# Performance work log

Hardware: AMD Instinct MI355X
Metric: run time of the kernel (lower is better)

The kernel has to match this reference:

```python
"""Hybrid bidirectional encoder trunk: 4 layers of parallel head groups (Hymba-style).

Each layer has two sub-layers, both adaLN-modulated by a per-sequence vector c:
  1) token mixing: RMSNorm -> adaLN shift/scale -> ONE combined input projection whose
     columns are partitioned into three head groups:
       A. Fourier channel groups (FNet): Re(2-D DFT over (positions, group channels)),
          then a per-group linear map,
       B. bidirectional RG-LRU (Griffin recurrent block): centred width-4 depthwise conv,
          one real-gated linear recurrence per direction (separate gates / decay), summed,
          multiplied by a GeLU gate branch,
       C. 2-D neighbourhood attention over the (ROWS x GRID_W) token grid with clamped
          min(8,ROWS) x 16 windows and a learned per-head relative position bias,
     outputs concatenated over head groups -> ONE output projection -> adaLN gate -> residual.
  2) channel mixing: RMSNorm -> adaLN shift/scale -> SwiGLU FFN -> adaLN gate -> residual.
Final RMSNorm.

Inputs: x (BATCH, SEQ, D_MODEL), c (BATCH, D_MODEL), per-layer parameters stacked on a
leading DEPTH axis. Output: (BATCH, SEQ, D_MODEL).
"""
import jax, jax.numpy as jnp
from jax import lax

D_MODEL = 1024
BATCH = 16
SEQ = 4096
DEPTH = 4

HEAD_DIM = 64
GRID_W = 64
D_FOURIER = D_MODEL // 4
D_LRU = 3 * D_MODEL // 8
D_NA = D_MODEL - D_FOURIER - D_LRU
D_MIX = D_FOURIER + D_LRU + D_NA
N_FOURIER_GROUPS = D_FOURIER // HEAD_DIM
N_LRU_HEADS = D_LRU // HEAD_DIM
N_NA_HEADS = D_NA // HEAD_DIM
D_IN = D_FOURIER + 2 * D_LRU + 3 * D_NA
CONV_W = 4
CONV_PAD_LEFT = 2
CONV_PAD_RIGHT = CONV_W - 1 - CONV_PAD_LEFT
LRU_C = 8.0
NA_KH = 8
NA_KW = 16
D_FF = -(-(8 * D_MODEL) // (3 * 256)) * 256
N_MOD = 6
EPS = 1e-6


def rms_norm(x, g):
    xf = x.astype(jnp.float32)
    y = xf * lax.rsqrt(jnp.mean(xf * xf, axis=-1, keepdims=True) + EPS)
    return (y * g.astype(jnp.float32)).astype(x.dtype)


def modulate(h, shift, scale):
    return h * (1 + scale[:, None, :]) + shift[:, None, :]


def fourier_mix(u, w_map):
    B, S, _ = u.shape
    ug = u.astype(jnp.float32).reshape(B, S, N_FOURIER_GROUPS, HEAD_DIM)
    f = jnp.real(jnp.fft.fft2(ug, axes=(1, 3), norm="ortho")).astype(u.dtype)
    y = jnp.einsum('bsgd,gde->bsge', f, w_map)
    return y.reshape(B, S, D_FOURIER)


def centred_depthwise_conv(u, w, b):
    S = u.shape[1]
    up = jnp.pad(u, ((0, 0), (CONV_PAD_LEFT, CONV_PAD_RIGHT), (0, 0)))
    y = sum(w[k] * up[:, k:k + S, :] for k in range(CONV_W))
    return y + b


def _linear_recurrence_combine(left, right):
    a_l, b_l = left
    a_r, b_r = right
    return a_l * a_r, a_r * b_l + b_r


def rg_lru_direction(u, w_a, b_a, w_x, b_x, lam, reverse):
    B, S, _ = u.shape
    uh = u.reshape(B, S, N_LRU_HEADS, HEAD_DIM)
    ra = jnp.einsum('bshd,hde->bshe', uh, w_a).reshape(B, S, D_LRU) + b_a
    rx = jnp.einsum('bshd,hde->bshe', uh, w_x).reshape(B, S, D_LRU) + b_x
    r = jax.nn.sigmoid(ra.astype(jnp.float32))
    i = jax.nn.sigmoid(rx.astype(jnp.float32))
    log_a = -LRU_C * r * jax.nn.softplus(-lam.astype(jnp.float32))
    a = jnp.exp(log_a)
    bterm = jnp.sqrt(-jnp.expm1(2.0 * log_a)) * (i * u.astype(jnp.float32))
    _, h = lax.associative_scan(_linear_recurrence_combine, (a, bterm), axis=1, reverse=reverse)
    return h


def neighbourhood_attention(q, k, v, rpb):
    B, S, H, dh = q.shape
    rows = S // GRID_W
    kh = min(NA_KH, rows)
    kw = NA_KW
    qg = q.reshape(B, rows, GRID_W, H, dh) * (HEAD_DIM ** -0.5)
    kg = k.reshape(B, rows, GRID_W, H, dh)
    vg = v.reshape(B, rows, GRID_W, H, dh)
    row_start = jnp.clip(jnp.arange(rows) - kh // 2, 0, rows - kh)
    cols = jnp.arange(GRID_W)
    col_start = jnp.clip(cols - kw // 2, 0, GRID_W - kw)
    col_idx = col_start[:, None] + jnp.arange(kw)[None, :]
    dc = col_idx - cols[:, None] + (NA_KW - 1)
    bias_c = rpb[:, :, dc]

    def one_row(r):
        rs = row_start[r]
        k_band = lax.dynamic_slice_in_dim(kg, rs, kh, axis=1)
        v_band = lax.dynamic_slice_in_dim(vg, rs, kh, axis=1)
        k_win = k_band[:, :, col_idx]
        v_win = v_band[:, :, col_idx]
        q_row = lax.dynamic_index_in_dim(qg, r, axis=1, keepdims=False)
        s = jnp.einsum('bqhd,brqkhd->bhqrk', q_row, k_win)
        dr = rs + jnp.arange(kh) - r + (NA_KH - 1)
        bias = jnp.transpose(bias_c[:, dr], (0, 2, 1, 3))
        s = s.astype(jnp.float32) + bias.astype(jnp.float32)
        p = jax.nn.softmax(s.reshape(B, H, GRID_W, kh * kw), axis=-1)
        p = p.reshape(B, H, GRID_W, kh, kw).astype(v.dtype)
        return jnp.einsum('bhqrk,brqkhd->bqhd', p, v_win)

    out = lax.map(one_row, jnp.arange(rows, dtype=jnp.int32))
    return jnp.transpose(out, (1, 0, 2, 3, 4)).reshape(B, S, H * dh)


def setup_inputs(seed: int = 0) -> dict:
    key = jax.random.key(seed)
    ks = jax.random.split(key, 24)
    f32 = jnp.float32

    def nrm(k, shape, scale):
        return jax.random.normal(k, shape, f32) * scale

    u = jax.random.uniform(ks[12], (DEPTH, 2, D_LRU), f32, minval=0.9, maxval=0.999)
    s = u ** (1.0 / LRU_C)
    lam = jnp.log(s) - jnp.log1p(-s)
    return {
        "x": nrm(ks[0], (BATCH, SEQ, D_MODEL), 1.0),
        "c": nrm(ks[1], (BATCH, D_MODEL), 1.0),
        "w_ada": nrm(ks[2], (DEPTH, D_MODEL, N_MOD * D_MODEL), 0.5 * D_MODEL ** -0.5),
        "b_ada": nrm(ks[3], (DEPTH, N_MOD * D_MODEL), 0.02),
        "g_mix": 1.0 + nrm(ks[4], (DEPTH, D_MODEL), 0.02),
        "g_ffn": 1.0 + nrm(ks[5], (DEPTH, D_MODEL), 0.02),
        "w_in": nrm(ks[6], (DEPTH, D_MODEL, D_IN), D_MODEL ** -0.5),
        "w_fourier": nrm(ks[7], (DEPTH, N_FOURIER_GROUPS, HEAD_DIM, HEAD_DIM), HEAD_DIM ** -0.5),
        "conv_w": nrm(ks[8], (DEPTH, CONV_W, D_LRU), 0.5),
        "conv_b": nrm(ks[9], (DEPTH, D_LRU), 0.02),
        "lru_w_a": nrm(ks[10], (DEPTH, 2, N_LRU_HEADS, HEAD_DIM, HEAD_DIM), HEAD_DIM ** -0.5),
        "lru_b_a": nrm(ks[11], (DEPTH, 2, D_LRU), 0.02),
        "lru_w_x": nrm(ks[13], (DEPTH, 2, N_LRU_HEADS, HEAD_DIM, HEAD_DIM), HEAD_DIM ** -0.5),
        "lru_b_x": nrm(ks[14], (DEPTH, 2, D_LRU), 0.02),
        "lru_lambda": lam,
        "na_rpb": nrm(ks[15], (DEPTH, N_NA_HEADS, 2 * NA_KH - 1, 2 * NA_KW - 1), 0.1),
        "w_out": nrm(ks[16], (DEPTH, D_MIX, D_MODEL), D_MIX ** -0.5),
        "w_ffn_gate": nrm(ks[17], (DEPTH, D_MODEL, D_FF), D_MODEL ** -0.5),
        "w_ffn_up": nrm(ks[18], (DEPTH, D_MODEL, D_FF), D_MODEL ** -0.5),
        "w_ffn_down": nrm(ks[19], (DEPTH, D_FF, D_MODEL), D_FF ** -0.5),
        "g_final": 1.0 + nrm(ks[20], (D_MODEL,), 0.02),
    }


def reference(x, c, w_ada, b_ada, g_mix, g_ffn, w_in, w_fourier, conv_w, conv_b,
              lru_w_a, lru_b_a, lru_w_x, lru_b_x, lru_lambda, na_rpb, w_out,
              w_ffn_gate, w_ffn_up, w_ffn_down, g_final):
    B, S, _ = x.shape
    c_act = jax.nn.silu(c)
    o1 = D_FOURIER
    o2 = o1 + D_LRU
    o3 = o2 + D_LRU
    o4 = o3 + D_NA
    o5 = o4 + D_NA
    for l in range(DEPTH):
        mod = c_act @ w_ada[l] + b_ada[l]
        sh1, sc1, gt1, sh2, sc2, gt2 = jnp.split(mod, N_MOD, axis=-1)

        h = modulate(rms_norm(x, g_mix[l]), sh1, sc1)
        p = h @ w_in[l]
        p_f, p_x, p_g = p[..., :o1], p[..., o1:o2], p[..., o2:o3]
        q = p[..., o3:o4].reshape(B, S, N_NA_HEADS, HEAD_DIM)
        k = p[..., o4:o5].reshape(B, S, N_NA_HEADS, HEAD_DIM)
        v = p[..., o5:].reshape(B, S, N_NA_HEADS, HEAD_DIM)

        y_f = fourier_mix(p_f, w_fourier[l])

        u = centred_depthwise_conv(p_x, conv_w[l], conv_b[l])
        h_fwd = rg_lru_direction(u, lru_w_a[l, 0], lru_b_a[l, 0], lru_w_x[l, 0],
                                 lru_b_x[l, 0], lru_lambda[l, 0], reverse=False)
        h_bwd = rg_lru_direction(u, lru_w_a[l, 1], lru_b_a[l, 1], lru_w_x[l, 1],
                                 lru_b_x[l, 1], lru_lambda[l, 1], reverse=True)
        y_l = jax.nn.gelu(p_g) * (h_fwd + h_bwd).astype(p_g.dtype)

        y_n = neighbourhood_attention(q, k, v, na_rpb[l])

        y = jnp.concatenate([y_f, y_l, y_n], axis=-1) @ w_out[l]
        x = x + gt1[:, None, :] * y

        h = modulate(rms_norm(x, g_ffn[l]), sh2, sc2)
        f = (jax.nn.silu(h @ w_ffn_gate[l]) * (h @ w_ffn_up[l])) @ w_ffn_down[l]
        x = x + gt2[:, None, :] * f
    return rms_norm(x, g_final)
```

## Files before the change

kernel.hip:

```cpp
#include <hip/hip_runtime.h>
#include <hip/hip_cooperative_groups.h>
#include <cstdio>
#include <cstdint>
namespace cg = cooperative_groups;
namespace pg8 {
#define PG8_LAS __attribute__((address_space(3)))
typedef unsigned short bf16_t;
typedef short bf16x8 __attribute__((ext_vector_type(8)));
typedef float f32x4 __attribute__((ext_vector_type(4)));
typedef unsigned u32x4 __attribute__((ext_vector_type(4)));
typedef unsigned u32x2 __attribute__((ext_vector_type(2)));
constexpr int BM = 256, BK = 64, HALF = 128, HTB = HALF * BK * 2  , STAGE_BYTES = 8 * HTB, NXCD = 8, WGM = 8;

__host__ __device__ __forceinline__ int lds_byte(int r, int c) { const int st = (r >> 4) * 2 + (c >> 5), rr = r & 15, cc = c & 31, ob = rr * 64 + cc * 2; return st * 1024 + (ob ^ (((ob >> 9) & 1) << 5)); }
__host__ __device__ __forceinline__ void stage_rc(int b, int& R, int& C) { const int st = b / 1024, sb = b % 1024, swz = sb ^ (((sb >> 9) & 1) << 5); R = (st >> 1) * 16 + swz / 64; C = (st & 1) * 32 + (swz % 64) / 2; }
__host__ __device__ __forceinline__ int perm32(int rho) { const int n = rho >> 4, i = rho & 15; return 8 * (i >> 2) + 4 * n + (i & 3); }

struct Unit { int pm, pn; };
struct Gemm { const bf16_t* A; const bf16_t* Bt; int M, N, K; };

struct StaticOrder {
    int nM, nN, nwg, G, c;
    __host__ __device__ void init(int M, int N, int G_, int c_) { nM = M / BM; nN = N / BM; nwg = nM * nN; G = G_; c = c_; }
    __host__ __device__ bool next(int i, Unit& u) const {
// ... 400 lines not shown
            const f32x4 gv = *(const f32x4*)(g + col), sc = *(const f32x4*)(modl + b * 6144 + sc_off + col), sh = *(const f32x4*)(modl + b * 6144 + sh_off + col);
            const f32x4 y = v[j] * rstd * gv * (sc + 1.0f) + sh;
            for (int q = 0; q < 4; ++q) DBG_CHK(dbg, y[q], 0);
            o8[64 * j] = pk4(y); }
    }
}
__device__ __forceinline__ void phase_final_norm(const bf16* xb, float* out, const float* g, int wave, int lane, int G) {
    const int gw = blockIdx.x * NWAVES + wave, NGW = G * NWAVES;
    for (int m = gw; m < T; m += NGW) {
        const u32x4* xr = (const u32x4*)(xb + (size_t)m * DM) + lane;
        f32x4 v[2][2]; float ss = 0.f;
#pragma unroll
        for (int j = 0; j < 2; ++j) { const u32x4 w = xr[64 * j];
            v[j][0] = (f32x4){bflo(w.x), bfhi(w.x), bflo(w.y), bfhi(w.y)}; v[j][1] = (f32x4){bflo(w.z), bfhi(w.z), bflo(w.w), bfhi(w.w)};
#pragma unroll
            for (int n = 0; n < 2; ++n) ss += (v[j][n][0] * v[j][n][0] + v[j][n][1] * v[j][n][1]) + (v[j][n][2] * v[j][n][2] + v[j][n][3] * v[j][n][3]); }
        const float rstd = rsqrtf(wave_sum(ss) * (1.0f / DM) + 1e-6f);
        float* orow = out + (size_t)m * DM + 8 * lane;
#pragma unroll
        for (int j = 0; j < 2; ++j)
#pragma unroll
            for (int n = 0; n < 2; ++n) { const f32x4 gv = *(const f32x4*)(g + 8 * lane + 512 * j + 4 * n); *(f32x4*)(orow + 512 * j + 4 * n) = v[j][n] * rstd * gv; }
    }
}
__device__ __forceinline__ void phase_xt0(const float* xin, const float* g, const float* modl, int sc_off, bf16* H, float* SS, int wave, int lane, int G) {
    const int gw = blockIdx.x * NWAVES + wave, NGW = G * NWAVES;
    for (int m = gw; m < T; m += NGW) {
        const int b = m >> 12;
        const f32x4* xr = (const f32x4*)(xin + (size_t)m * DM) + lane;
        u32x2* o8 = (u32x2*)(H + (size_t)m * DM) + lane;
        float ss = 0.f;
#pragma unroll
        for (int j = 0; j < 4; ++j) { const f32x4 v = xr[64 * j]; ss += (v[0] * v[0] + v[1] * v[1]) + (v[2] * v[2] + v[3] * v[3]);
            const int col = 4 * lane + 256 * j;
            const f32x4 gv = *(const f32x4*)(g + col), sc = *(const f32x4*)(modl + b * 6144 + sc_off + col);
            o8[64 * j] = pk4(v * gv * (sc + 1.0f)); }
        ss = wave_sum(ss);
        if (lane < 16) SS[(size_t)m * 16 + lane] = (lane == 0) ? ss : 0.f;
    }
}
__device__ __forceinline__ void phase_bias(unsigned char* ws, int wave, int lane, int G) {
    const int gw = blockIdx.x * NWAVES + wave, NGW = G * NWAVES, fr = lane & 15, fq = lane >> 4;
    constexpr int TIN = DINP / 16, TGU = 5632 / 16, PER_L = TIN + TGU;
    for (int it = gw; it < DEPTH * PER_L; it += NGW) {
        const int l = it / PER_L; int r = it % PER_L; const bool gu = r >= TIN; if (gu) r -= TIN;
        const bf16* Wt = gu ? (const bf16*)(ws + WS_WGU) + (size_t)l * 5632 * DM : (const bf16*)(ws + WS_WIN) + (size_t)l * DINP * DM;
        const float* sh = (const float*)(ws + WS_MOD) + (size_t)l * NBATCH * 6144 + (gu ? 3072 : 0) + (size_t)fr * 6144 + 8 * fq;
        const bf16* wp = Wt + (size_t)(16 * r + fr) * DM + 8 * fq;
        f32x4 acc = (f32x4){0.f, 0.f, 0.f, 0.f};
#pragma unroll 4
        for (int ks = 0; ks < 32; ++ks) { const bf16x8 wf = *(const bf16x8*)(wp + 32 * ks);
            const f32x4 s0 = *(const f32x4*)(sh + 32 * ks), s1 = *(const f32x4*)(sh + 32 * ks + 4);
            u32x4 sw; sw.x = pk2(s0[0], s0[1]); sw.y = pk2(s0[2], s0[3]); sw.z = pk2(s1[0], s1[1]); sw.w = pk2(s1[2], s1[3]);
            acc = mfma16(wf, __builtin_bit_cast(bf16x8, sw), acc); }
        float* dst = gu ? (float*)(ws + WS_BGU) + ((size_t)l * NBATCH + fr) * 5632 : (float*)(ws + WS_BIN) + ((size_t)l * NBATCH + fr) * DINP;
        *(f32x4*)(dst + 16 * r + 4 * fq) = acc;
    }
}

constexpr int F_C = 0, F_S = 9216, F_NS = 18432, F_T0 = 27648, F_T1 = 36864, F_T2 = 46080, F_T3 = 55296, F_W = 64512;
__device__ __forceinline__ void build_dft_tables(LAS unsigned char* lds, int tid) {
    for (int i = tid; i < 4096; i += NTHR) { const int r = i >> 6, c = i & 63, m = (r * c) & 63; const float ang = (float)m * (1.0f / 32.0f);
        const float cs = cospif(ang), sn = sinpif(ang);
        const unsigned pc = pk2(cs, sn), pn = pk2(-sn, 0.f);
        *(LAS bf16*)(lds + F_C + r * 144 + c * 2) = (bf16)(pc & 0xffffu);
        *(LAS bf16*)(lds + F_S + r * 144 + c * 2) = (bf16)(pc >> 16);
        *(LAS bf16*)(lds + F_NS + r * 144 + c * 2) = (bf16)(pn & 0xffffu); }
}
__device__ __forceinline__ u32x4 fourier1_load(const bf16* P, int item, int tid) {
    const int s2 = item & 63, bg = item >> 6, g = bg & 3, b = bg >> 2, s1 = tid >> 3, c8 = tid & 7;
    return *(const u32x4*)(P + (size_t)(b * SEQ + 64 * s1 + s2) * DINP + 64 * g + 8 * c8);
}
__device__ __forceinline__ void fourier1_item(LAS unsigned char* lds, u32x4 vpre, bf16* Z2, int item, int tid, int wave, int lane, unsigned* dbg) {
    const int s2 = item & 63, bg = item >> 6, g = bg & 3, b = bg >> 2, fr = lane & 15, fq = lane >> 4;
    { const int s1 = tid >> 3, c8 = tid & 7; *(LAS u32x4*)(lds + F_T0 + s1 * 144 + c8 * 16) = vpre; }
    LDS_BARRIER();
    const int ib = wave >> 1;
    { const bf16x8 x0 = LDS_FRAG(lds + F_T0 + (16 * ib + fr) * 144 + fq * 16), x1 = LDS_FRAG(lds + F_T0 + (16 * ib + fr) * 144 + fq * 16 + 64);
#pragma unroll
      for (int jj = 0; jj < 2; ++jj) { const int jb = 2 * (wave & 1) + jj, off = (16 * jb + fr) * 144 + fq * 16;
          const bf16x8 c0 = LDS_FRAG(lds + F_C + off), c1 = LDS_FRAG(lds + F_C + off + 64), n0 = LDS_FRAG(lds + F_NS + off), n1 = LDS_FRAG(lds + F_NS + off + 64);
          f32x4 aA = mfma16(x0, c0, (f32x4){0.f, 0.f, 0.f, 0.f}); aA = mfma16(x1, c1, aA);
          f32x4 aB = mfma16(x0, n0, (f32x4){0.f, 0.f, 0.f, 0.f}); aB = mfma16(x1, n1, aB);
          for (int q = 0; q < 4; ++q) { DBG2(dbg, aA[q], 1); DBG2(dbg, aB[q], 1); }
          const int so = (16 * jb + fr) * 144 + (16 * ib + 4 * fq) * 2;
          *(LAS u32x2*)(lds + F_T2 + so) = pk4(aA); *(LAS u32x2*)(lds + F_T3 + so) = pk4(aB); } }
    LDS_BARRIER();
    { const int ao = (16 * ib + fr) * 144 + fq * 16;
      const bf16x8 a0 = LDS_FRAG(lds + F_T2 + ao), a1 = LDS_FRAG(lds + F_T2 + ao + 64), b0 = LDS_FRAG(lds + F_T3 + ao), b1 = LDS_FRAG(lds + F_T3 + ao + 64);
#pragma unroll
      for (int jj = 0; jj < 2; ++jj) { const int jb = 2 * (wave & 1) + jj, off = (16 * jb + fr) * 144 + fq * 16;
          const bf16x8 c0 = LDS_FRAG(lds + F_C + off), c1 = LDS_FRAG(lds + F_C + off + 64), s0 = LDS_FRAG(lds + F_S + off), s1 = LDS_FRAG(lds + F_S + off + 64),
                       n0 = LDS_FRAG(lds + F_NS + off), n1 = LDS_FRAG(lds + F_NS + off + 64);
          f32x4 zr = mfma16(a0, c0, (f32x4){0.f, 0.f, 0.f, 0.f}); zr = mfma16(a1, c1, zr); zr = mfma16(b0, s0, zr); zr = mfma16(b1, s1, zr);
          f32x4 zi = mfma16(b0, c0, (f32x4){0.f, 0.f, 0.f, 0.f}); zi = mfma16(b1, c1, zi); zi = mfma16(a0, n0, zi); zi = mfma16(a1, n1, zi);
          for (int q = 0; q < 4; ++q) { DBG2(dbg, zr[q], 2); DBG2(dbg, zi[q], 2); }
          const int k1 = 16 * jb + fr; const float ang = (float)(s2 * k1) * (1.0f / 2048.0f); const float ct = cospif(ang), st = sinpif(ang);
          const f32x4 wr_ = zr * ct + zi * st, wi_ = zi * ct - zr * st;
          for (int q = 0; q < 4; ++q) { DBG2(dbg, wr_[q], 3); DBG2(dbg, wi_[q], 3); }
          bf16* dst = Z2 + ((size_t)((bg * 64 + k1) * 64 + s2)) * 128 + 16 * ib + 4 * fq;
          *(u32x2*)dst = pk4(wr_); *(u32x2*)(dst + 64) = pk4(wi_); } }
}
struct F2Pre { u32x4 re, im, w; };
__device__ __forceinline__ F2Pre fourier2_load(const bf16* Z2, const bf16* WFl, int item, int tid) {
    const int g = (item >> 6) & 3, s2 = tid >> 3, c8 = tid & 7;
    const bf16* src = Z2 + ((size_t)(item * 64 + s2)) * 128 + 8 * c8;
    F2Pre p; p.re = *(const u32x4*)src; p.im = *(const u32x4*)(src + 64); p.w = *(const u32x4*)(WFl + g * 4096 + s2 * 64 + 8 * c8); return p;
}
__device__ __forceinline__ void fourier2_item(LAS unsigned char* lds, const F2Pre pre, bf16* Y, int item, int tid, int wave, int lane, unsigned* dbg) {
    const int k1 = item & 63, bg = item >> 6, g = bg & 3, b = bg >> 2, fr = lane & 15, fq = lane >> 4;
    { const int s2 = tid >> 3, c8 = tid & 7;
      *(LAS u32x4*)(lds + F_T0 + s2 * 144 + c8 * 16) = pre.re; *(LAS u32x4*)(lds + F_T1 + s2 * 144 + c8 * 16) = pre.im; *(LAS u32x4*)(lds + F_W + s2 * 144 + c8 * 16) = pre.w; }
    LDS_BARRIER();
    const int ib = wave >> 1;
    { const int xo = (16 * ib + fr) * 144 + fq * 16;
      const bf16x8 r0 = LDS_FRAG(lds + F_T0 + xo), r1 = LDS_FRAG(lds + F_T0 + xo + 64), i0 = LDS_FRAG(lds + F_T1 + xo), i1 = LDS_FRAG(lds + F_T1 + xo + 64);
#pragma unroll
      for (int jj = 0; jj < 2; ++jj) { const int jb = 2 * (wave & 1) + jj, off = (16 * jb + fr) * 144 + fq * 16;
          const bf16x8 w0 = LDS_FRAG(lds + F_W + off), w1 = LDS_FRAG(lds + F_W + off + 64);
          f32x4 qr = mfma16(r0, w0, (f32x4){0.f, 0.f, 0.f, 0.f}); qr = mfma16(r1, w1, qr);
          f32x4 qi = mfma16(i0, w0, (f32x4){0.f, 0.f, 0.f, 0.f}); qi = mfma16(i1, w1, qi);
          for (int q = 0; q < 4; ++q) { DBG2(dbg, qr[q], 5); DBG2(dbg, qi[q], 5); }
          const int so = (16 * jb + fr) * 144 + (16 * ib + 4 * fq) * 2;
          *(LAS u32x2*)(lds + F_T2 + so) = pk4(qr); *(LAS u32x2*)(lds + F_T3 + so) = pk4(qi); } }
    LDS_BARRIER();
    { const int ao = (16 * ib + fr) * 144 + fq * 16;
      const bf16x8 a0 = LDS_FRAG(lds + F_T2 + ao), a1 = LDS_FRAG(lds + F_T2 + ao + 64), b0 = LDS_FRAG(lds + F_T3 + ao), b1 = LDS_FRAG(lds + F_T3 + ao + 64);
#pragma unroll
      for (int jj = 0; jj < 2; ++jj) { const int jb = 2 * (wave & 1) + jj, off = (16 * jb + fr) * 144 + fq * 16;
          const bf16x8 c0 = LDS_FRAG(lds + F_C + off), c1 = LDS_FRAG(lds + F_C + off + 64), s0 = LDS_FRAG(lds + F_S + off), s1 = LDS_FRAG(lds + F_S + off + 64);
          f32x4 x = mfma16(a0, c0, (f32x4){0.f, 0.f, 0.f, 0.f}); x = mfma16(a1, c1, x); x = mfma16(b0, s0, x); x = mfma16(b1, s1, x);
          const int k2 = 16 * jb + fr;
          for (int q = 0; q < 8; ++q) { DBG2(dbg, bflo((unsigned)(unsigned short)c0[q]), 0); DBG2(dbg, bflo((unsigned)(unsigned short)c1[q]), 0); DBG2(dbg, bflo((unsigned)(unsigned short)s0[q]), 1); DBG2(dbg, bflo((unsigned)(unsigned short)s1[q]), 1);
              DBG2(dbg, bflo((unsigned)(unsigned short)a0[q]), 2); DBG2(dbg, bflo((unsigned)(unsigned short)a1[q]), 2); DBG2(dbg, bflo((unsigned)(unsigned short)b0[q]), 3); DBG2(dbg, bflo((unsigned)(unsigned short)b1[q]), 3); }
          for (int q = 0; q < 4; ++q) DBG2(dbg, x[q], 4);
          *(u32x2*)(Y + (size_t)(b * SEQ + k1 + 64 * k2) * DM + 64 * g + 16 * ib + 4 * fq) = pk4(x * (1.0f / 512.0f)); } }
}

constexpr int L_UB = 0, L_UF = 9216, L_AB = 26624, L_ARR = 17408, L_SEG = 96256;
struct LruPtrs { const bf16* P; const bf16* WL; const float *cw, *cb, *ba, *bx, *lam; float* car; const float* hin; bf16* Y; unsigned* dbg; };
__device__ __forceinline__ float one_minus_exp(float w) {
    const float ser = -w * (1.0f + w * (0.5f + w * (0.16666667f + w * 0.041666668f)));
    return (w > -0.03f) ? ser : 1.0f - __expf(w);
}
template <int PASS> __device__ __forceinline__ void lru_phase(LAS unsigned char* lds, const LruPtrs& q, int l, int tid, int wave, int lane, int G) {
    constexpr int NIT = NBATCH * 64 * 6;
    const int fr = lane & 15, fq = lane >> 4;
    const int ct = tid >> 3, c8 = tid & 7;
    const int gdir = wave >> 2, geb = wave & 3;
    const int e0 = 16 * geb + 4 * fq;
    float cw[4][8], cbv[8];
    bf16x8 wa0, wa1, wx0, wx1; f32x4 ba, bx, sp;
    int hcur = -1;
    u32x4 pxn[4]; u32x4 pgn; float hinn = 0.f;
    const int per_blk = (NIT + G - 1) / G;
    int it = blockIdx.x * per_blk; const int it_end = min(it + per_blk, NIT);
    auto issue = [&](int item) {
        const int h = item >> 10, br = item & 1023, r = br & 63, b = br >> 6;
        const int ch0 = 64 * h + 8 * c8;
#pragma unroll
        for (int k = 0; k < 4; ++k) { const int s = 64 * r + ct + k - 2; const int sc = min(max(s, 0), SEQ - 1);
            pxn[k] = *(const u32x4*)(q.P + (size_t)(b * SEQ + sc) * DINP + 256 + ch0); }
        if (PASS == 2) { pgn = *(const u32x4*)(q.P + (size_t)(b * SEQ + 64 * r + ct) * DINP + 640 + ch0);
            hinn = q.hin[((b * 64 + r) * 2 + (wave >> 2)) * DLRU + 64 * h + lane]; }
    };
    if (it < it_end) issue(it);
    for (; it < it_end; ++it) {
        const int h = it >> 10, br = it & 1023, r = br & 63, b = br >> 6;
        const int t0 = b * SEQ + 64 * r;
        if (h != hcur) { hcur = h;
            const int ch0 = 64 * h + 8 * c8;
#pragma unroll
            for (int k = 0; k < 4; ++k) { const f32x4 w0 = *(const f32x4*)(q.cw + (l * 4 + k) * DLRU + ch0), w1 = *(const f32x4*)(q.cw + (l * 4 + k) * DLRU + ch0 + 4);
                cw[k][0] = w0[0]; cw[k][1] = w0[1]; cw[k][2] = w0[2]; cw[k][3] = w0[3]; cw[k][4] = w1[0]; cw[k][5] = w1[1]; cw[k][6] = w1[2]; cw[k][7] = w1[3]; }
            { const f32x4 c0 = *(const f32x4*)(q.cb + l * DLRU + ch0), c1 = *(const f32x4*)(q.cb + l * DLRU + ch0 + 4);
              cbv[0] = c0[0]; cbv[1] = c0[1]; cbv[2] = c0[2]; cbv[3] = c0[3]; cbv[4] = c1[0]; cbv[5] = c1[1]; cbv[6] = c1[2]; cbv[7] = c1[3]; }
            const bf16* Wa = q.WL + (size_t)((((l * 2 + gdir) * 2 + 0) * 6) + h) * 4096 + (16 * geb + fr) * 64 + 8 * fq;
            const bf16* Wx = q.WL + (size_t)((((l * 2 + gdir) * 2 + 1) * 6) + h) * 4096 + (16 * geb + fr) * 64 + 8 * fq;
            wa0 = *(const bf16x8*)Wa; wa1 = *(const bf16x8*)(Wa + 32); wx0 = *(const bf16x8*)Wx; wx1 = *(const bf16x8*)(Wx + 32);
            const int chg = (l * 2 + gdir) * DLRU + 64 * h + e0;
            ba = *(const f32x4*)(q.ba + chg) * -1.4426950408889634f; bx = *(const f32x4*)(q.bx + chg) * -1.4426950408889634f;
            const f32x4 lam = *(const f32x4*)(q.lam + chg);
#pragma unroll
            for (int j = 0; j < 4; ++j) sp[j] = -8.0f * 1.4426950408889634f * log1pf(expf(-lam[j])); }
        { float u[8];
#pragma unroll
          for (int j = 0; j < 8; ++j) u[j] = cbv[j];
#pragma unroll
          for (int k = 0; k < 4; ++k) { const int sq = 64 * r + ct + k - 2; const bool inb = (sq >= 0) && (sq < SEQ);
              u32x4 raw = pxn[k]; if (!inb) raw = (u32x4){0u, 0u, 0u, 0u};
              u[0] += cw[k][0] * bflo(raw.x); u[1] += cw[k][1] * bfhi(raw.x); u[2] += cw[k][2] * bflo(raw.y); u[3] += cw[k][3] * bfhi(raw.y);
              u[4] += cw[k][4] * bflo(raw.z); u[5] += cw[k][5] * bfhi(raw.z); u[6] += cw[k][6] * bflo(raw.w); u[7] += cw[k][7] * bfhi(raw.w); }
          u32x4 pb; pb.x = pk2(u[0], u[1]); pb.y = pk2(u[2], u[3]); pb.z = pk2(u[4], u[5]); pb.w = pk2(u[6], u[7]);
          *(LAS u32x4*)(lds + L_UB + ct * 144 + c8 * 16) = pb;
          *(LAS f32x4*)(lds + L_UF + (ct * 68 + 8 * c8) * 4) = (f32x4){u[0], u[1], u[2], u[3]};
          *(LAS f32x4*)(lds + L_UF + (ct * 68 + 8 * c8 + 4) * 4) = (f32x4){u[4], u[5], u[6], u[7]}; }
        const u32x4 graw = pgn; const float hin_cur = hinn;
        if (it + 1 < it_end) issue(it + 1);
        LDS_BARRIER();
        { LAS unsigned char* Aa = lds + L_AB + gdir * 2 * L_ARR; LAS unsigned char* Bb = Aa + L_ARR;
#pragma unroll
          for (int tb = 0; tb < 4; ++tb) { const int t = 16 * tb + fr;
              const bf16x8 u0 = LDS_FRAG(lds + L_UB + t * 144 + fq * 16), u1 = LDS_FRAG(lds + L_UB + t * 144 + fq * 16 + 64);
              f32x4 ga = mfma16(wa0, u0, (f32x4){0.f, 0.f, 0.f, 0.f}); ga = mfma16(wa1, u1, ga);
              f32x4 gx = mfma16(wx0, u0, (f32x4){0.f, 0.f, 0.f, 0.f}); gx = mfma16(wx1, u1, gx);
              const f32x4 uf = *(const LAS f32x4*)(lds + L_UF + (t * 68 + e0) * 4);
              f32x4 av, bv;
#pragma unroll
              for (int j = 0; j < 4; ++j) {
                  const float d1 = 1.0f + __builtin_amdgcn_exp2f(fminf(ga[j] + ba[j], 30.0f)), d2 = 1.0f + __builtin_amdgcn_exp2f(fminf(gx[j] + bx[j], 30.0f));
                  const float rc = __builtin_amdgcn_rcpf(d1 * d2), rg = rc * d2, ig = rc * d1;
                  const float aa = __builtin_amdgcn_exp2f(rg * sp[j]);
                  av[j] = aa; bv[j] = __builtin_amdgcn_sqrtf(fmaf(-aa, aa, 1.0f)) * (ig * uf[j]); }
              *(LAS f32x4*)(Aa + (t * 68 + e0) * 4) = av; *(LAS f32x4*)(Bb + (t * 68 + e0) * 4) = bv; } }
        LDS_BARRIER();
        { const int dir = wave >> 2, seg = wave & 3, e = lane;
          const LAS float* ap = (const LAS float*)(lds + L_AB + dir * 2 * L_ARR) + (16 * seg) * 68 + e;
          LAS float* bp = (LAS float*)(lds + L_AB + dir * 2 * L_ARR + L_ARR) + (16 * seg) * 68 + e;
          float av[16], bv[16];
#pragma unroll
          for (int i = 0; i < 16; ++i) { av[i] = ap[i * 68]; bv[i] = bp[i * 68]; }
          float Pm = 1.f, H = 0.f;
          if (dir == 0) {
#pragma unroll
              for (int i = 0; i < 16; ++i) { H = av[i] * H + bv[i]; Pm *= av[i]; } }
          else {
#pragma unroll
              for (int i = 15; i >= 0; --i) { H = av[i] * H + bv[i]; Pm *= av[i]; } }
          typedef float f32x2v __attribute__((ext_vector_type(2)));
          LAS f32x2v* sg = (LAS f32x2v*)(lds + L_SEG);
          sg[(dir * 4 + seg) * 64 + e] = (f32x2v){Pm, H};
          LDS_BARRIER();
          if (PASS == 1) {
              if (seg == 0) { float Pc = 1.f, Hc = 0.f;
#pragma unroll
                  for (int s = 0; s < 4; ++s) { const f32x2v ph = sg[(dir * 4 + (dir == 0 ? s : 3 - s)) * 64 + e]; Hc = ph.x * Hc + ph.y; Pc *= ph.x; }
                  *(float2*)(q.car + 2 * (size_t)(((b * 64 + r) * 2 + dir) * DLRU + 64 * h + e)) = make_float2(Pc, Hc); }
          } else {
              float Hc = hin_cur;
#pragma unroll
              for (int s = 0; s < 3; ++s) { const int sidx = (dir == 0) ? s : 3 - s; const bool use = (dir == 0) ? (s < seg) : (sidx > seg);
                  const f32x2v ph = sg[(dir * 4 + sidx) * 64 + e]; if (use) Hc = ph.x * Hc + ph.y; }
              if (dir == 0) {
#pragma unroll
                  for (int i = 0; i < 16; ++i) { Hc = av[i] * Hc + bv[i]; bp[i * 68] = Hc; } }
              else {
#pragma unroll
                  for (int i = 15; i >= 0; --i) { Hc = av[i] * Hc + bv[i]; bp[i * 68] = Hc; } }
          } }
        if (PASS == 2) {
            LDS_BARRIER();
            const size_t tok = (size_t)(t0 + ct);
            const LAS float* B0 = (const LAS float*)(lds + L_AB + L_ARR) + ct * 68 + 8 * c8; const LAS float* B1 = (const LAS float*)(lds + L_AB + 3 * L_ARR) + ct * 68 + 8 * c8;
            const f32x4 h0 = *(const LAS f32x4*)B0 + *(const LAS f32x4*)B1, h1 = *(const LAS f32x4*)(B0 + 4) + *(const LAS f32x4*)(B1 + 4);
            float gv[8] = {bflo(graw.x), bfhi(graw.x), bflo(graw.y), bfhi(graw.y), bflo(graw.z), bfhi(graw.z), bflo(graw.w), bfhi(graw.w)};
            float hs[8] = {h0[0], h0[1], h0[2], h0[3], h1[0], h1[1], h1[2], h1[3]}, y[8];
#pragma unroll
            for (int j = 0; j < 8; ++j) { const float x = gv[j], z = 0.7978845608028654f * (x + 0.044715f * x * x * x); y[j] = x * sigmoidf_(2.0f * z) * hs[j]; }
            u32x4 o; o.x = pk2(y[0], y[1]); o.y = pk2(y[2], y[3]); o.z = pk2(y[4], y[5]); o.w = pk2(y[6], y[7]);
            *(u32x4*)(q.Y + tok * DM + 256 + 64 * h + 8 * c8) = o;
        }
        LDS_BARRIER();
    }
}
__device__ __forceinline__ void lru_carry_scan(const float* car, float* hin, int tid) {
    const int gt = blockIdx.x * NTHR + tid;
    if (gt < NBATCH * 2 * DLRU) { const int ch = gt % DLRU, dir = (gt / DLRU) & 1, b = gt / (2 * DLRU);
        typedef float f32x2c __attribute__((ext_vector_type(2)));
        float H = 0.f;
#pragma unroll 1
        for (int rb = 0; rb < 4; ++rb) {
            f32x2c pe[16];
#pragma unroll
            for (int k = 0; k < 16; ++k) { const int r = (dir == 0) ? (16 * rb + k) : (63 - 16 * rb - k);
                pe[k] = *(const f32x2c*)(car + 2 * (size_t)(((b * 64 + r) * 2 + dir) * DLRU + ch)); }
            __builtin_amdgcn_sched_barrier(0);
#pragma unroll
            for (int k = 0; k < 16; ++k) { const int r = (dir == 0) ? (16 * rb + k) : (63 - 16 * rb - k);
                hin[((b * 64 + r) * 2 + dir) * DLRU + ch] = H; H = pe[k].x * H + pe[k].y; }
            __builtin_amdgcn_sched_barrier(0); } }
}

constexpr int N_K = 0, N_V = 73728, N_VS = 584, N_RPB = 148480;
constexpr float LOG2E = 1.4426950408889634f;
__device__ __forceinline__ void na_store_row(LAS unsigned char* lds, int slot, int col, int ch, u32x4 kraw, u32x4 vraw) {
    const int key = slot * 64 + col;
    *(LAS u32x4*)(lds + N_K + key * 128 + ((ch ^ (key & 7)) << 4)) = kraw;
    LAS bf16* vt = (LAS bf16*)(lds + N_V) + (8 * ch) * N_VS + key;
    vt[0 * N_VS] = (bf16)(vraw.x & 0xffffu); vt[1 * N_VS] = (bf16)(vraw.x >> 16); vt[2 * N_VS] = (bf16)(vraw.y & 0xffffu); vt[3 * N_VS] = (bf16)(vraw.y >> 16);
    vt[4 * N_VS] = (bf16)(vraw.z & 0xffffu); vt[5 * N_VS] = (bf16)(vraw.z >> 16); vt[6 * N_VS] = (bf16)(vraw.w & 0xffffu); vt[7 * N_VS] = (bf16)(vraw.w >> 16);
}
__device__ __forceinline__ void na_phase(LAS unsigned char* lds, const bf16* P, const float* rpb, bf16* Y, int tid, int wave, int lane, int G) {
    const int fr = lane & 15, fq = lane >> 4;
    const int rsel = wave >> 2, qb = wave & 3;
    const int kstart = min(max(16 * qb - 8, 0), 32);
    const int c = 16 * qb + fr, cs = min(max(c - 8, 0), 48);
    float madd[2][4]; int dcc[2][4];
#pragma unroll
    for (int t = 0; t < 2; ++t)
#pragma unroll
        for (int j = 0; j < 4; ++j) { const int kc = kstart + 16 * t + 4 * fq + j; madd[t][j] = (kc >= cs && kc < cs + 16) ? 0.0f : -1e30f; dcc[t][j] = min(max(kc - c + 15, 0), 30); }
    const int lcol = tid >> 3, lch = tid & 7;
    const LAS float* rl = (const LAS float*)(lds + N_RPB);
    for (int run = blockIdx.x; run < NBATCH * 6 * 8; run += G) {
        const int bh = run >> 3, kq = run & 7, h = bh % 6, b = bh / 6;
        const bf16* Pb = P + (size_t)b * SEQ * DINP + 64 * h;
        LDS_BARRIER();
        { const int bl0 = min(max(8 * kq - 4, 0), 56);
          u32x4 kk[9], vv[9];
#pragma unroll
          for (int i = 0; i < 9; ++i) { const bf16* src = Pb + (size_t)((bl0 + i) * 64 + lcol) * DINP + 8 * lch;
              kk[i] = *(const u32x4*)(src + 1408); vv[i] = *(const u32x4*)(src + 1792); }
          __builtin_amdgcn_sched_barrier(0);
#pragma unroll
          for (int i = 0; i < 9; ++i) na_store_row(lds, (bl0 + i) % 9, lcol, lch, kk[i], vv[i]);
          if (tid < 465) ((LAS float*)(lds + N_RPB))[tid] = rpb[h * 465 + tid] * LOG2E; }
        bf16x8 qn0, qn1;
        { const bf16* qp = Pb + (size_t)((8 * kq + rsel) * 64 + c) * DINP + 1024 + 8 * fq; qn0 = *(const bf16x8*)qp; qn1 = *(const bf16x8*)(qp + 32); }
        LDS_BARRIER();
#pragma unroll 1
        for (int i = 0; i < 4; ++i) {
            const int r0 = 8 * kq + 2 * i, band_lo = min(max(r0 - 4, 0), 56);
            const bool more = i < 3; const int bln = min(max(r0 - 2, 0), 56); const bool shift = more && (bln != band_lo);
            const bf16x8 q0 = qn0, q1 = qn1;
            u32x4 kpre[2], vpre[2];
            if (more) { const bf16* qp = Pb + (size_t)((r0 + 2 + rsel) * 64 + c) * DINP + 1024 + 8 * fq; qn0 = *(const bf16x8*)qp; qn1 = *(const bf16x8*)(qp + 32); }
#pragma unroll
            for (int j = 0; j < 2; ++j) { const int grow = min(band_lo + 9 + j, 63); const bf16* src = Pb + (size_t)(grow * 64 + lcol) * DINP + 8 * lch;
                if (shift) { kpre[j] = *(const u32x4*)(src + 1408); vpre[j] = *(const u32x4*)(src + 1792); } }
            { const int r = r0 + rsel, rs = min(max(r - 4, 0), 56);
              const int slot0 = rs % 9;
              f32x4 s[8][2]; float mx = -1e30f;
#pragma unroll
              for (int g2 = 0; g2 < 4; ++g2) {
                  bf16x8 kf[2][2][2]; float bw[2][2][4];
#pragma unroll
                  for (int u = 0; u < 2; ++u) { const int kr = 2 * g2 + u; int slot = slot0 + kr; slot = (slot >= 9) ? slot - 9 : slot; const int dr31 = (rs + kr - r + 7) * 31;
#pragma unroll
                      for (int t = 0; t < 2; ++t) { const int key = slot * 64 + kstart + 16 * t + fr; const LAS unsigned char* ka = lds + N_K + key * 128;
                          kf[u][t][0] = LDS_FRAG(ka + ((fq ^ (key & 7)) << 4)); kf[u][t][1] = LDS_FRAG(ka + (((4 + fq) ^ (key & 7)) << 4));
#pragma unroll
                          for (int j = 0; j < 4; ++j) bw[u][t][j] = rl[dr31 + dcc[t][j]]; } }
                  __builtin_amdgcn_sched_barrier(0);
#pragma unroll
                  for (int u = 0; u < 2; ++u)
#pragma unroll
                      for (int t = 0; t < 2; ++t) { f32x4 acc = mfma16(kf[u][t][0], q0, (f32x4){0.f, 0.f, 0.f, 0.f}); acc = mfma16(kf[u][t][1], q1, acc);
#pragma unroll
                          for (int j = 0; j < 4; ++j) { const float v = (acc[j] + bw[u][t][j]) + madd[t][j]; acc[j] = v; mx = fmaxf(mx, v); }
                          s[2 * g2 + u][t] = acc; }
                  __builtin_amdgcn_sched_barrier(0); }
              mx = fmaxf(mx, __shfl_xor(mx, 16)); mx = fmaxf(mx, __shfl_xor(mx, 32));
              float sum = 0.f;
#pragma unroll
              for (int kr = 0; kr < 8; ++kr)
#pragma unroll
                  for (int t = 0; t < 2; ++t)
#pragma unroll
                      for (int j = 0; j < 4; ++j) { const float p = __builtin_amdgcn_exp2f(s[kr][t][j] - mx); s[kr][t][j] = p; sum += p; }
              sum += __shfl_xor(sum, 16); sum += __shfl_xor(sum, 32);
              f32x4 O[4];
#pragma unroll
              for (int db = 0; db < 4; ++db) O[db] = (f32x4){0.f, 0.f, 0.f, 0.f};
              const LAS bf16* vbase = (const LAS bf16*)(lds + N_V) + fr * N_VS + kstart + 4 * fq;
              u32x2 va[2][4], vb[2][4];
#pragma unroll
              for (int db = 0; db < 4; ++db) { const LAS bf16* vp = vbase + 16 * db * N_VS + slot0 * 64; va[0][db] = *(const LAS u32x2*)vp; vb[0][db] = *(const LAS u32x2*)(vp + 16); }
#pragma unroll
              for (int kr = 0; kr < 8; ++kr) {
                  if (kr < 7) { int slot = slot0 + kr + 1; slot = (slot >= 9) ? slot - 9 : slot;
#pragma unroll
                      for (int db = 0; db < 4; ++db) { const LAS bf16* vp = vbase + 16 * db * N_VS + slot * 64; va[(kr + 1) & 1][db] = *(const LAS u32x2*)vp; vb[(kr + 1) & 1][db] = *(const LAS u32x2*)(vp + 16); } }
                  __builtin_amdgcn_sched_barrier(0);
                  const u32x2 pa = pk4(s[kr][0]), pb = pk4(s[kr][1]); u32x4 pw; pw.x = pa.x; pw.y = pa.y; pw.z = pb.x; pw.w = pb.y;
                  const bf16x8 pf = __builtin_bit_cast(bf16x8, pw);
#pragma unroll
                  for (int db = 0; db < 4; ++db) { u32x4 vw; vw.x = va[kr & 1][db].x; vw.y = va[kr & 1][db].y; vw.z = vb[kr & 1][db].x; vw.w = vb[kr & 1][db].y;
                      O[db] = mfma16(__builtin_bit_cast(bf16x8, vw), pf, O[db]); }
                  __builtin_amdgcn_sched_barrier(0); }
              const float inv = __builtin_amdgcn_rcpf(sum);
              bf16* yp = Y + (size_t)(b * SEQ + r * 64 + c) * DM + 640 + 64 * h + 4 * fq;
#pragma unroll
              for (int db = 0; db < 4; ++db) *(u32x2*)(yp + 16 * db) = pk4(O[db] * inv); }
            if (more) {
                LDS_BARRIER();
                if (shift) {
#pragma unroll
                    for (int j = 0; j < 2; ++j) { const int grow = band_lo + 9 + j; if (grow <= 63) na_store_row(lds, grow % 9, lcol, lch, kpre[j], vpre[j]); } }
                LDS_BARRIER();
            }
        }
    }
    LDS_BARRIER();
}

typedef __attribute__((address_space(1))) unsigned gu32;
#define RLX_AGENT __ATOMIC_RELAXED, __HIP_MEMORY_SCOPE_AGENT
#define XB_TMO      128
#define XB_XCNT(j)  (256  + 64 * (j))
#define XB_XSUB(j)  (1280 + 64 * (j))
#define XB_XGEN(j)  (2304 + 64 * (j))
#define XB_TOP      3328
#define XB_TOPGEN   3392
#define XCD_BAR_WORDS 3456
#define XB_SPIN_CAP (1u << 18)

__device__ __forceinline__ unsigned xb_ld(unsigned* p)              { return __hip_atomic_load(p, __ATOMIC_RELAXED, __HIP_MEMORY_SCOPE_AGENT); }
__device__ __forceinline__ unsigned xb_add(unsigned* p, unsigned v) { return __hip_atomic_fetch_add(p, v, __ATOMIC_RELAXED, __HIP_MEMORY_SCOPE_AGENT); }
__device__ __forceinline__ unsigned xb_xcc_id() { return (unsigned)__builtin_amdgcn_s_getreg((3 << 11) | 20) & 0xFu; }
#define XB_SPIN(cond, bar) do { unsigned _sp = 0; while (cond) { __builtin_amdgcn_s_sleep(1); \
    if ((++_sp & 255u) == 0u) { if (xb_ld(&(bar)[XB_TMO])) break; if (_sp > XB_SPIN_CAP) { atomicAdd(&(bar)[XB_TMO], 1u); break; } } } } while (0)

struct XcdBarrier {
    unsigned* bar; unsigned x;
    volatile LAS unsigned* st;
};

__device__ __forceinline__ XcdBarrier xcd_barrier_post(unsigned* bar, volatile LAS unsigned* st) {
    XcdBarrier b; b.bar = bar; b.x = xb_xcc_id(); b.st = st;
    if (threadIdx.x == 0) (void)xb_add(&bar[XB_XCNT(b.x)], 1u);
    return b;
}
__device__ __forceinline__ void xcd_barrier_complete(unsigned* bar, unsigned x, unsigned& nloc, unsigned& nx) {
    const unsigned G = gridDim.x * gridDim.y * gridDim.z;
    unsigned sum, cnt, mine, sp = 0u;
    for (;;) {
        sum = 0u; cnt = 0u; mine = 0u;
#pragma unroll
        for (unsigned j = 0; j < 16; ++j) { const unsigned c = xb_ld(&bar[XB_XCNT(j)]); sum += c; cnt += (c > 0u) ? 1u : 0u; mine = (j == x) ? c : mine; }
        if (sum == G) break;
        __builtin_amdgcn_s_sleep(1);
        if ((++sp & 255u) == 0u) { if (xb_ld(&bar[XB_TMO])) break; if (sp > XB_SPIN_CAP) { atomicAdd(&bar[XB_TMO], 1u); break; } }
    }
    nloc = mine > 0u ? mine : 1u; nx = cnt > 0u ? cnt : 1u;
}

__device__ __forceinline__ void xcd_barrier(const XcdBarrier& b) {
    asm volatile("s_waitcnt vmcnt(0)" ::: "memory");
    __syncthreads();
    if (threadIdx.x == 0) {
        unsigned* bar = b.bar;
        __builtin_amdgcn_s_waitcnt(0);
        unsigned nloc = b.st[0], nx = b.st[1];
        if (nloc == 0u) { xcd_barrier_complete(bar, b.x, nloc, nx); b.st[0] = nloc; b.st[1] = nx; }
        const unsigned old = xb_add(&bar[XB_XSUB(b.x)], 1u);
        const unsigned gen = old / nloc;
        if (old + 1u == (gen + 1u) * nloc) {
            __builtin_amdgcn_fence(__ATOMIC_RELEASE, "agent");
            asm volatile("s_waitcnt vmcnt(0)" ::: "memory");
            const unsigned og = xb_add(&bar[XB_TOP], 1u);
            const unsigned tg = og / nx;
            if (og + 1u == (tg + 1u) * nx) xb_add(&bar[XB_TOPGEN], 1u);
            else XB_SPIN(xb_ld(&bar[XB_TOPGEN]) == tg, bar);
            __builtin_amdgcn_fence(__ATOMIC_ACQUIRE, "agent");
            xb_add(&bar[XB_XGEN(b.x)], 1u);
            asm volatile("s_waitcnt vmcnt(0)" ::: "memory");
        } else {
            XB_SPIN(xb_ld(&bar[XB_XGEN(b.x)]) == gen, bar);
            __builtin_amdgcn_fence(__ATOMIC_ACQUIRE, "agent");
            asm volatile("s_waitcnt vmcnt(0)" ::: "memory");
        }
    }
    __syncthreads();
}


#ifndef REP_NA
#define REP_NA 1
#endif
#ifndef REP_F
#define REP_F 1
#endif
#ifndef REP_L
#define REP_L 1
#endif
#ifndef REP_N
#define REP_N 1
#endif
#ifndef REP_G1
#define REP_G1 1
#endif
#ifndef REP_G3
#define REP_G3 1
#endif
#ifndef REP_S
#define REP_S 1
#endif
__global__ void __launch_bounds__(NTHR, 2) fwd_megakernel(Args a) {
    extern __shared__ __attribute__((aligned(16))) unsigned char lds_raw[];
    LAS unsigned char* lds = (LAS unsigned char*)lds_raw;
    cg::grid_group grid = cg::this_grid();
    const int G = gridDim.x;
#define GRID_SYNC_CG() do { asm volatile("s_waitcnt vmcnt(0) lgkmcnt(0)" ::: "memory"); grid.sync(); __builtin_amdgcn_fence(__ATOMIC_ACQUIRE, "agent"); asm volatile("s_waitcnt vmcnt(0)" ::: "memory"); } while (0)
#define GRID_SYNC() do { for (int rs_ = 0; rs_ < REP_S; ++rs_) xcd_barrier(xbar); } while (0)
#define FRESH() int t_ = threadIdx.x; asm volatile("" : "+v"(t_)); const int tid = t_, lane = tid & 63, wave = __builtin_amdgcn_readfirstlane(tid >> 6); (void)lane; (void)wave;
    unsigned char* ws = a.ws;
    bf16* const Hb = (bf16*)(ws + WS_H); bf16* const Pb = (bf16*)(ws + WS_P); bf16* const Yb = (bf16*)(ws + WS_Y); bf16* const HIDb = (bf16*)(ws + WS_HID);
    bf16* const Z2 = (bf16*)(ws + WS_H);
    float* const out = a.out;
    volatile LAS unsigned* xst = (volatile LAS unsigned*)(lds + LDS_BYTES - 16);
    if (threadIdx.x < 4) xst[threadIdx.x] = 0u;
    __syncthreads();
    const XcdBarrier xbar = xcd_barrier_post((unsigned*)(ws + WS_BAR), xst);

#ifndef REP_PA
#define REP_PA 1
#endif
    for (int rep = 0; rep < REP_PA; ++rep) { FRESH(); phase_prologue_a(a, lds, tid, wave, lane, G); __syncthreads(); }
    GRID_SYNC_CG();
    { FRESH(); phase_prologue_b(a, tid, G); }
    GRID_SYNC();

    { FRESH(); phase_xt0(a.in[0], a.in[4], (const float*)(ws + WS_MOD), 1024, Hb, (float*)(ws + WS_SS), wave, lane, G); phase_bias(ws, wave, lane, G); }
    GRID_SYNC();
    float* const SSb = (float*)(ws + WS_SS);
    bf16* const XBb = (bf16*)(ws + WS_XB);
    for (int l = 0; l < DEPTH; ++l) {
        const float* modl = (const float*)(ws + WS_MOD) + (size_t)l * NBATCH * 6144;
        for (int rep = 0; rep < REP_G1; ++rep) { pg8::Gemm g{Hb, (const bf16*)(ws + WS_WIN) + (size_t)l * DINP * DM, T, DINP, DM}; pg8::StaticOrder S; S.init(T, DINP, G, (int)blockIdx.x);
          pg8::EpiP E{Pb, DINP, SSb, (const float*)(ws + WS_BIN) + (size_t)l * NBATCH * DINP, DINP};
          pg8::gemm_phase<pg8::EpiP, pg8::StaticOrder, true, true>(lds, g, S, E); }
        GRID_SYNC();
        LruPtrs lp{Pb, (const bf16*)(ws + WS_WLRU), a.in[8], a.in[9], a.in[11], a.in[13], a.in[14], (float*)(ws + WS_CAR), (const float*)(ws + WS_HIN), Yb, nullptr};
        for (int rep = 0; rep < REP_L; ++rep) { FRESH(); lru_phase<1>(lds, lp, l, tid, wave, lane, G); }
        GRID_SYNC();
        { FRESH(); lru_carry_scan((const float*)(ws + WS_CAR), (float*)(ws + WS_HIN), tid); }
        for (int rep = 0; rep < REP_F; ++rep) { FRESH(); build_dft_tables(lds, tid); __syncthreads();
          { int it = blockIdx.x; u32x4 cur = fourier1_load(Pb, it < NBATCH * 4 * 64 ? it : 0, tid);
            for (; it < NBATCH * 4 * 64; it += G) { u32x4 nxt = cur; if (it + G < NBATCH * 4 * 64) nxt = fourier1_load(Pb, it + G, tid);
                fourier1_item(lds, cur, Z2, it, tid, wave, lane, nullptr); cur = nxt; } }
          __syncthreads(); }
        for (int rep = 0; rep < REP_NA; ++rep) { FRESH(); na_phase(lds, Pb, a.in[15] + (size_t)l * 6 * 465, Yb, tid, wave, lane, G); }
        GRID_SYNC();
        for (int rep = 0; rep < REP_F; ++rep) { FRESH(); build_dft_tables(lds, tid); __syncthreads();
          { const bf16* WFl = (const bf16*)(ws + WS_WF) + (size_t)l * 4 * 4096; int it = blockIdx.x; F2Pre cur = fourier2_load(Z2, WFl, it < NBATCH * 4 * 64 ? it : 0, tid);
            for (; it < NBATCH * 4 * 64; it += G) { F2Pre nxt = cur; if (it + G < NBATCH * 4 * 64) nxt = fourier2_load(Z2, WFl, it + G, tid);
                fourier2_item(lds, cur, Yb, it, tid, wave, lane, nullptr); cur = nxt; } }
          __syncthreads(); }
        for (int rep = 0; rep < REP_L; ++rep) { FRESH(); lru_phase<2>(lds, lp, l, tid, wave, lane, G); }
        GRID_SYNC();
        { pg8::Gemm g{Yb, (const bf16*)(ws + WS_WOUT) + (size_t)l * DM * DM, T, DM, DM}; pg8::StaticOrder S; S.init(T, DM, G, (int)blockIdx.x);
          pg8::EpiRes E{l == 0 ? a.in[0] : nullptr, l == 0 ? nullptr : XBb, XBb, modl + 2048, a.in[5] + l * DM, modl + 4096, Hb, SSb};
          pg8::gemm_phase<pg8::EpiRes, pg8::StaticOrder, true, true>(lds, g, S, E); }
        GRID_SYNC();
        for (int rep = 0; rep < REP_G3; ++rep) { pg8::Gemm g{Hb, (const bf16*)(ws + WS_WGU) + (size_t)l * 5632 * DM, T, 5632, DM}; pg8::StaticOrder S; S.init(T, 5632, G, (int)blockIdx.x);
          pg8::EpiSwiGLU E{HIDb, SSb, (const float*)(ws + WS_BGU) + (size_t)l * NBATCH * 5632};
          pg8::gemm_phase<pg8::EpiSwiGLU, pg8::StaticOrder, true, true>(lds, g, S, E); }
        GRID_SYNC();
        { pg8::Gemm g{HIDb, (const bf16*)(ws + WS_WDN) + (size_t)l * DM * DFF, T, DM, DFF}; pg8::StaticOrder S; S.init(T, DM, G, (int)blockIdx.x);
          const bool more = (l + 1 < DEPTH);
          pg8::EpiRes E{nullptr, XBb, XBb, modl + 5120, more ? a.in[4] + (l + 1) * DM : nullptr, more ? modl + NBATCH * 6144 + 1024 : modl, Hb, SSb};
          pg8::gemm_phase<pg8::EpiRes, pg8::StaticOrder, true, true>(lds, g, S, E); }
        GRID_SYNC();
    }
    { FRESH(); phase_final_norm(XBb, out, a.in[20], wave, lane, G); }
}

extern "C" void kernel_launch(void* const* d_in, const int* in_sizes, int n_in, void* d_out, int out_size, void* d_ws, size_t ws_size, hipStream_t stream) {
    static int grid_blocks = 0;
    if (grid_blocks == 0) {
        if (n_in != 21 || out_size != T * DM || ws_size < WS_END) { fprintf(stderr, "kernel_launch: unexpected problem (n_in %d, out %d, ws %zu)\n", n_in, out_size, ws_size); grid_blocks = -1; return; }
        int dev = 0, cus = 0, per_cu = 0;
        hipGetDevice(&dev);
        hipDeviceGetAttribute(&cus, hipDeviceAttributeMultiprocessorCount, dev);
        if (hipFuncSetAttribute((const void*)fwd_megakernel, hipFuncAttributeMaxDynamicSharedMemorySize, LDS_BYTES) != hipSuccess) { fprintf(stderr, "kernel_launch: hipFuncSetAttribute failed\n"); grid_blocks = -1; return; }
        if (hipOccupancyMaxActiveBlocksPerMultiprocessor(&per_cu, (const void*)fwd_megakernel, NTHR, LDS_BYTES) != hipSuccess || per_cu < 1) { fprintf(stderr, "kernel_launch: occupancy query failed (%d)\n", per_cu); per_cu = 1; (void)hipGetLastError(); }
        grid_blocks = cus * per_cu;
    }
    if (grid_blocks < 0) return;
    Args a{};
    for (int i = 0; i < 21; ++i) a.in[i] = (const float*)d_in[i];
    a.out = (float*)d_out; a.ws = (unsigned char*)d_ws;
    if (hipMemsetAsync((unsigned char*)d_ws + WS_BAR, 0, XCD_BAR_WORDS * 4, stream) != hipSuccess) { fprintf(stderr, "kernel_launch: memset of the barrier words failed\n"); return; }
    void* args[] = {&a};
    hipError_t e = hipLaunchCooperativeKernel((const void*)fwd_megakernel, dim3(grid_blocks), dim3(NTHR), args, LDS_BYTES, stream);
    if (e != hipSuccess) fprintf(stderr, "cooperative launch failed: %s (grid %d)\n", hipGetErrorString(e), grid_blocks);
}
```

Baseline: 8.088 ms.

## Use contiguous per-block work ranges for neighbourhood attention and Fourier phases

The neighbourhood-attention phase now gives each block a contiguous range of (batch, head, row-pair) items instead of grid-strided 8-row chunks. The K/V band is loaded into the LDS ring only when the (batch, head) changes, and otherwise slides forward row by row. Both Fourier phases likewise move from grid-stride to contiguous blocked ranges. This aims to balance work across the persistent grid and cut redundant band reloads, at the cost of possible imbalance and different cache locality when item counts do not divide evenly.

```diff
diff --git a/kernel.hip b/kernel.hip
--- a/kernel.hip
+++ b/kernel.hip
@@ -726,26 +726,28 @@
         for (int j = 0; j < 4; ++j) { const int kc = kstart + 16 * t + 4 * fq + j; madd[t][j] = (kc >= cs && kc < cs + 16) ? 0.0f : -1e30f; dcc[t][j] = min(max(kc - c + 15, 0), 30); }
     const int lcol = tid >> 3, lch = tid & 7;
     const LAS float* rl = (const LAS float*)(lds + N_RPB);
-    for (int run = blockIdx.x; run < NBATCH * 6 * 8; run += G) {
-        const int bh = run >> 3, kq = run & 7, h = bh % 6, b = bh / 6;
-        const bf16* Pb = P + (size_t)b * SEQ * DINP + 64 * h;
-        LDS_BARRIER();
-        { const int bl0 = min(max(8 * kq - 4, 0), 56);
-          u32x4 kk[9], vv[9];
-#pragma unroll
-          for (int i = 0; i < 9; ++i) { const bf16* src = Pb + (size_t)((bl0 + i) * 64 + lcol) * DINP + 8 * lch;
-              kk[i] = *(const u32x4*)(src + 1408); vv[i] = *(const u32x4*)(src + 1792); }
-          __builtin_amdgcn_sched_barrier(0);
-#pragma unroll
-          for (int i = 0; i < 9; ++i) na_store_row(lds, (bl0 + i) % 9, lcol, lch, kk[i], vv[i]);
-          if (tid < 465) ((LAS float*)(lds + N_RPB))[tid] = rpb[h * 465 + tid] * LOG2E; }
-        bf16x8 qn0, qn1;
-        { const bf16* qp = Pb + (size_t)((8 * kq + rsel) * 64 + c) * DINP + 1024 + 8 * fq; qn0 = *(const bf16x8*)qp; qn1 = *(const bf16x8*)(qp + 32); }
-        LDS_BARRIER();
+    const int per_blk = (NBATCH * 6 * 32 + G - 1) / G;
+    int pp = blockIdx.x * per_blk; const int pp_end = min(pp + per_blk, NBATCH * 6 * 32);
+    int prev_bh = -1; bf16x8 qn0, qn1;
+    {
 #pragma unroll 1
-        for (int i = 0; i < 4; ++i) {
-            const int r0 = 8 * kq + 2 * i, band_lo = min(max(r0 - 4, 0), 56);
-            const bool more = i < 3; const int bln = min(max(r0 - 2, 0), 56); const bool shift = more && (bln != band_lo);
+        for (; pp < pp_end; ++pp) {
+            const int bh = pp >> 5, rp = pp & 31, h = bh % 6, b = bh / 6;
+            const bf16* Pb = P + (size_t)b * SEQ * DINP + 64 * h;
+            const int r0 = 2 * rp, band_lo = min(max(r0 - 4, 0), 56);
+            if (bh != prev_bh) { prev_bh = bh;
+                LDS_BARRIER();
+                { u32x4 kk[9], vv[9];
+#pragma unroll
+                  for (int i = 0; i < 9; ++i) { const bf16* src = Pb + (size_t)(min(band_lo + i, 63) * 64 + lcol) * DINP + 8 * lch;
+                      kk[i] = *(const u32x4*)(src + 1408); vv[i] = *(const u32x4*)(src + 1792); }
+                  __builtin_amdgcn_sched_barrier(0);
+#pragma unroll
+                  for (int i = 0; i < 9; ++i) if (band_lo + i <= 63) na_store_row(lds, (band_lo + i) % 9, lcol, lch, kk[i], vv[i]);
+                  if (tid < 465) ((LAS float*)(lds + N_RPB))[tid] = rpb[h * 465 + tid] * LOG2E; }
+                { const bf16* qp = Pb + (size_t)((r0 + rsel) * 64 + c) * DINP + 1024 + 8 * fq; qn0 = *(const bf16x8*)qp; qn1 = *(const bf16x8*)(qp + 32); }
+                LDS_BARRIER(); }
+            const bool more = (pp + 1 < pp_end) && (rp < 31); const int bln = min(max(r0 - 2, 0), 56); const bool shift = more && (bln != band_lo);
             const bf16x8 q0 = qn0, q1 = qn1;
             u32x4 kpre[2], vpre[2];
             if (more) { const bf16* qp = Pb + (size_t)((r0 + 2 + rsel) * 64 + c) * DINP + 1024 + 8 * fq; qn0 = *(const bf16x8*)qp; qn1 = *(const bf16x8*)(qp + 32); }
@@ -950,15 +952,17 @@
         GRID_SYNC();
         { FRESH(); lru_carry_scan((const float*)(ws + WS_CAR), (float*)(ws + WS_HIN), tid); }
         for (int rep = 0; rep < REP_F; ++rep) { FRESH(); build_dft_tables(lds, tid); __syncthreads();
-          { int it = blockIdx.x; u32x4 cur = fourier1_load(Pb, it < NBATCH * 4 * 64 ? it : 0, tid);
-            for (; it < NBATCH * 4 * 64; it += G) { u32x4 nxt = cur; if (it + G < NBATCH * 4 * 64) nxt = fourier1_load(Pb, it + G, tid);
+          { constexpr int NF = NBATCH * 4 * 64; const int perf = (NF + G - 1) / G; int it = blockIdx.x * perf; const int ite = min(it + perf, NF);
+            u32x4 cur = fourier1_load(Pb, it < NF ? it : 0, tid);
+            for (; it < ite; ++it) { u32x4 nxt = cur; if (it + 1 < ite) nxt = fourier1_load(Pb, it + 1, tid);
                 fourier1_item(lds, cur, Z2, it, tid, wave, lane, nullptr); cur = nxt; } }
           __syncthreads(); }
         for (int rep = 0; rep < REP_NA; ++rep) { FRESH(); na_phase(lds, Pb, a.in[15] + (size_t)l * 6 * 465, Yb, tid, wave, lane, G); }
         GRID_SYNC();
         for (int rep = 0; rep < REP_F; ++rep) { FRESH(); build_dft_tables(lds, tid); __syncthreads();
-          { const bf16* WFl = (const bf16*)(ws + WS_WF) + (size_t)l * 4 * 4096; int it = blockIdx.x; F2Pre cur = fourier2_load(Z2, WFl, it < NBATCH * 4 * 64 ? it : 0, tid);
-            for (; it < NBATCH * 4 * 64; it += G) { F2Pre nxt = cur; if (it + G < NBATCH * 4 * 64) nxt = fourier2_load(Z2, WFl, it + G, tid);
+          { const bf16* WFl = (const bf16*)(ws + WS_WF) + (size_t)l * 4 * 4096; constexpr int NF = NBATCH * 4 * 64; const int perf = (NF + G - 1) / G; int it = blockIdx.x * perf; const int ite = min(it + perf, NF);
+            F2Pre cur = fourier2_load(Z2, WFl, it < NF ? it : 0, tid);
+            for (; it < ite; ++it) { F2Pre nxt = cur; if (it + 1 < ite) nxt = fourier2_load(Z2, WFl, it + 1, tid);
                 fourier2_item(lds, cur, Yb, it, tid, wave, lane, nullptr); cur = nxt; } }
           __syncthreads(); }
         for (int rep = 0; rep < REP_L; ++rep) { FRESH(); lru_phase<2>(lds, lp, l, tid, wave, lane, G); }
```

Result: no change. 8.103 ms, median of 2 (+0.2%).
